# Kernel tuning notes

Measured on AMD Instinct MI355X. Metric: run time of the kernel, lower is better.

The kernel has to match this reference:

```python
"""One inference step of a hybrid streaming encoder (1 layer) for two request groups sharing weights.

Layer (pre-RMSNorm, adaLN shift/scale/gate from a per-sequence conditioning vector c):
  h   = RMSNorm(x) * (1 + scale1) + shift1
  z   = h @ w_in  (single combined input projection, columns partitioned among head groups)
        conv group  (512 ch, 8 channel groups): B, C, u   -> y_c = B * dwconv3_causal(C * u)
        diff-attn group (4 heads): q, k (two 64-d halves per head), v (128-d per head)
             o_h = (softmax(q1 k1^T/8 + alibi) - lambda * softmax(q2 k2^T/8 + alibi)) v
             o_h = RMSNorm_128(o_h) * (1 - lambda_init), block-causal chunk mask (CHUNK=64)
  x   = x + gate1 * (concat(y_c, o) @ w_o)
  h   = RMSNorm(x) * (1 + scale2) + shift2
  x   = x + gate2 * (relu(h @ w_mlp1) ** 2 @ w_mlp2)
  y   = RMSNorm_final(x)

Inputs:
  x_prompt (BATCH, SEQ, D_MODEL), x_sample (DEC_BATCH, DEC_SEQ, D_MODEL)
  cache_k (DEPTH, DEC_BATCH, PAST_LEN, N_ATT_HEADS, 2*DQK), cache_v (DEPTH, DEC_BATCH, PAST_LEN, N_ATT_HEADS, DV)
  state_conv (DEPTH, DEC_BATCH, CONV_K-1, CONV_CH)
  c_prompt (BATCH, D_MODEL), c_sample (DEC_BATCH, D_MODEL), then weights (leading DEPTH axis).
Output tuple:
  (y_prompt (BATCH, SEQ, D_MODEL),
   y_sample (DEC_BATCH, DEC_SEQ, D_MODEL),
   k_prompt (DEPTH, BATCH, SEQ, N_ATT_HEADS, 2*DQK), v_prompt (DEPTH, BATCH, SEQ, N_ATT_HEADS, DV),
   conv_prompt (DEPTH, BATCH, CONV_K-1, CONV_CH),
   k_sample (DEPTH, DEC_BATCH, DEC_SEQ, N_ATT_HEADS, 2*DQK), v_sample (DEPTH, DEC_BATCH, DEC_SEQ, N_ATT_HEADS, DV),
   conv_sample (DEPTH, DEC_BATCH, CONV_K-1, CONV_CH))
"""
import math
import jax, jax.numpy as jnp
from jax import lax

D_MODEL = 1024
BATCH = 8
SEQ = 8192
DEPTH = 1
DEC_BATCH = 32
DEC_SEQ = 32
PAST_LEN = 1024

CHUNK = 64
Q_BLOCK = 128
MIX_WIDTH = D_MODEL
CONV_CH = MIX_WIDTH // 2
CONV_K = 3
N_ATT_HEADS = 4
DV = (MIX_WIDTH - CONV_CH) // N_ATT_HEADS
DQK = DV // 2
D_FF = 4 * D_MODEL
EPS = 1e-5
NEG_INF = -1e30
ATT_QK = N_ATT_HEADS * 2 * DQK
ATT_V = N_ATT_HEADS * DV
IN_WIDTH = 3 * CONV_CH + 2 * ATT_QK + ATT_V
SPLITS = [CONV_CH, 2 * CONV_CH, 3 * CONV_CH, 3 * CONV_CH + ATT_QK, 3 * CONV_CH + 2 * ATT_QK]


def rmsnorm(x, g):
    xf = x.astype(jnp.float32)
    y = xf * lax.rsqrt(jnp.mean(xf * xf, axis=-1, keepdims=True) + EPS) * g.astype(jnp.float32)
    return y.astype(x.dtype)


def alibi_slopes(n_heads):
    return jnp.asarray([2.0 ** (-8.0 * (i + 1) / n_heads) for i in range(n_heads)], dtype=jnp.float32)


def lambda_init_fn(layer_idx):
    return 0.8 - 0.6 * math.exp(-0.3 * layer_idx)


def diff_attention(q, k, v, q_pos, k_pos, lam):
    """q (b,tq,H,2,DQK), k (b,tk,H,2,DQK), v (b,tk,H,DV), q_pos (tq,), k_pos (tk,) -> (b,tq,H,DV)."""
    b, tq = q.shape[0], q.shape[1]
    slopes = alibi_slopes(N_ATT_HEADS)
    scale = DQK ** -0.5
    vf = v.astype(jnp.float32)

    def attend(args):
        qb, pb = args
        dist = jnp.abs(pb[:, None] - k_pos[None, :]).astype(jnp.float32)
        allowed = (k_pos[None, :] // CHUNK) <= (pb[:, None] // CHUNK)
        bias = -slopes[:, None, None] * dist[None]
        s = jnp.einsum('bqhcd,bkhcd->bhcqk', qb, k).astype(jnp.float32) * scale + bias[None, :, None]
        s = jnp.where(allowed[None, None, None], s, NEG_INF)
        p = jax.nn.softmax(s, axis=-1)
        w = p[:, :, 0] - lam * p[:, :, 1]
        return jnp.einsum('bhqk,bkhe->bqhe', w, vf).astype(q.dtype)

    if tq > Q_BLOCK and tq % Q_BLOCK == 0:
        nb = tq // Q_BLOCK
        qb = jnp.swapaxes(q.reshape(b, nb, Q_BLOCK, N_ATT_HEADS, 2, DQK), 0, 1)
        pb = q_pos.reshape(nb, Q_BLOCK)
        o = lax.map(attend, (qb, pb))
        return jnp.swapaxes(o, 0, 1).reshape(b, tq, N_ATT_HEADS, DV)
    return attend((q, q_pos))


def token_mix(h, w_in, conv_w, lq1, lk1, lq2, lk2, subln_g, w_o, conv_past, k_past, v_past,
              q_pos, k_pos, lam_init):
    b, t, _ = h.shape
    z = h @ w_in
    bg, cg, u, q, k, v = jnp.split(z, SPLITS, axis=-1)
    uc = cg * u
    padded = jnp.concatenate([conv_past.astype(uc.dtype), uc], axis=1)
    conv = conv_w[0] * padded[:, 0:t] + conv_w[1] * padded[:, 1:t + 1] + conv_w[2] * padded[:, 2:t + 2]
    y_conv = bg * conv
    new_conv = padded[:, -(CONV_K - 1):]
    k_new = k.reshape(b, t, N_ATT_HEADS, 2 * DQK)
    v_new = v.reshape(b, t, N_ATT_HEADS, DV)
    if k_past is None:
        k_all, v_all = k_new, v_new
    else:
        k_all = jnp.concatenate([k_past.astype(k_new.dtype), k_new], axis=1)
        v_all = jnp.concatenate([v_past.astype(v_new.dtype), v_new], axis=1)
    lam = (jnp.exp(jnp.sum(lq1.astype(jnp.float32) * lk1.astype(jnp.float32)))
           - jnp.exp(jnp.sum(lq2.astype(jnp.float32) * lk2.astype(jnp.float32))) + lam_init)
    o = diff_attention(q.reshape(b, t, N_ATT_HEADS, 2, DQK),
                       k_all.reshape(b, -1, N_ATT_HEADS, 2, DQK), v_all, q_pos, k_pos, lam)
    o = rmsnorm(o, subln_g) * (1.0 - lam_init)
    y = jnp.concatenate([y_conv, o.reshape(b, t, ATT_V)], axis=-1) @ w_o
    return y, k_new, v_new, new_conv


def run_layer(x, c, l, lam_init, norm1_g, norm2_g, w_ada, b_ada, w_in, conv_w, lambda_q1, lambda_k1,
              lambda_q2, lambda_k2, subln_g, w_o, w_mlp1, w_mlp2, conv_past, k_past, v_past, q_pos, k_pos):
    mod = jax.nn.silu(c) @ w_ada[l] + b_ada[l]
    sh1, sc1, g1, sh2, sc2, g2 = [m[:, None, :] for m in jnp.split(mod, 6, axis=-1)]
    h = rmsnorm(x, norm1_g[l]) * (1.0 + sc1) + sh1
    mix, k_new, v_new, conv_new = token_mix(h, w_in[l], conv_w[l], lambda_q1[l], lambda_k1[l],
                                            lambda_q2[l], lambda_k2[l], subln_g[l], w_o[l],
                                            conv_past, k_past, v_past, q_pos, k_pos, lam_init)
    x = x + g1 * mix
    h = rmsnorm(x, norm2_g[l]) * (1.0 + sc2) + sh2
    x = x + g2 * (jnp.square(jax.nn.relu(h @ w_mlp1[l])) @ w_mlp2[l])
    return x, k_new, v_new, conv_new


def setup_inputs(seed: int = 0) -> dict:
    key = jax.random.key(seed)
    ks = jax.random.split(key, 24)
    f32 = jnp.float32
    nrm = lambda k, shape, s: jax.random.normal(k, shape, f32) * s
    return {
        "x_prompt": nrm(ks[0], (BATCH, SEQ, D_MODEL), 1.0),
        "x_sample": nrm(ks[1], (DEC_BATCH, DEC_SEQ, D_MODEL), 1.0),
        "cache_k": nrm(ks[2], (DEPTH, DEC_BATCH, PAST_LEN, N_ATT_HEADS, 2 * DQK), 1.0),
        "cache_v": nrm(ks[3], (DEPTH, DEC_BATCH, PAST_LEN, N_ATT_HEADS, DV), 1.0),
        "state_conv": nrm(ks[4], (DEPTH, DEC_BATCH, CONV_K - 1, CONV_CH), 1.0),
        "c_prompt": nrm(ks[5], (BATCH, D_MODEL), 1.0),
        "c_sample": nrm(ks[6], (DEC_BATCH, D_MODEL), 1.0),
        "norm1_g": 1.0 + nrm(ks[7], (DEPTH, D_MODEL), 0.02),
        "norm2_g": 1.0 + nrm(ks[8], (DEPTH, D_MODEL), 0.02),
        "w_ada": nrm(ks[9], (DEPTH, D_MODEL, 6 * D_MODEL), 0.5 * D_MODEL ** -0.5),
        "b_ada": nrm(ks[10], (DEPTH, 6 * D_MODEL), 0.01),
        "w_in": nrm(ks[11], (DEPTH, D_MODEL, IN_WIDTH), D_MODEL ** -0.5),
        "conv_w": nrm(ks[12], (DEPTH, CONV_K, CONV_CH), CONV_K ** -0.5),
        "lambda_q1": nrm(ks[13], (DEPTH, DQK), 0.1),
        "lambda_k1": nrm(ks[14], (DEPTH, DQK), 0.1),
        "lambda_q2": nrm(ks[15], (DEPTH, DQK), 0.1),
        "lambda_k2": nrm(ks[16], (DEPTH, DQK), 0.1),
        "subln_g": 1.0 + nrm(ks[17], (DEPTH, DV), 0.02),
        "w_o": nrm(ks[18], (DEPTH, MIX_WIDTH, D_MODEL), MIX_WIDTH ** -0.5),
        "w_mlp1": nrm(ks[19], (DEPTH, D_MODEL, D_FF), D_MODEL ** -0.5),
        "w_mlp2": nrm(ks[20], (DEPTH, D_FF, D_MODEL), D_FF ** -0.5),
        "final_g": 1.0 + nrm(ks[21], (D_MODEL,), 0.02),
    }


def reference(x_prompt, x_sample, cache_k, cache_v, state_conv, c_prompt, c_sample,
              norm1_g, norm2_g, w_ada, b_ada, w_in, conv_w, lambda_q1, lambda_k1, lambda_q2, lambda_k2,
              subln_g, w_o, w_mlp1, w_mlp2, final_g):
    b_p, t_p = x_prompt.shape[0], x_prompt.shape[1]
    t_s = x_sample.shape[1]
    past = cache_k.shape[2]
    pos_p = jnp.arange(t_p, dtype=jnp.int32)
    q_pos_s = past + jnp.arange(t_s, dtype=jnp.int32)
    k_pos_s = jnp.arange(past + t_s, dtype=jnp.int32)
    weights = (norm1_g, norm2_g, w_ada, b_ada, w_in, conv_w, lambda_q1, lambda_k1,
               lambda_q2, lambda_k2, subln_g, w_o, w_mlp1, w_mlp2)
    xp, xs = x_prompt, x_sample
    kp_l, vp_l, cp_l, ksl, vsl, csl = [], [], [], [], [], []
    for l in range(DEPTH):
        lam_init = lambda_init_fn(l)
        zero_pad = jnp.zeros((b_p, CONV_K - 1, CONV_CH), xp.dtype)
        xp, kp, vp, cp = run_layer(xp, c_prompt, l, lam_init, *weights, zero_pad, None, None, pos_p, pos_p)
        xs, kn, vn, cn = run_layer(xs, c_sample, l, lam_init, *weights, state_conv[l], cache_k[l], cache_v[l],
                                   q_pos_s, k_pos_s)
        kp_l.append(kp); vp_l.append(vp); cp_l.append(cp)
        ksl.append(kn); vsl.append(vn); csl.append(cn)
    y_prompt = rmsnorm(xp, final_g)
    y_sample = rmsnorm(xs, final_g)
    return (y_prompt, y_sample, jnp.stack(kp_l), jnp.stack(vp_l), jnp.stack(cp_l),
            jnp.stack(ksl), jnp.stack(vsl), jnp.stack(csl))
```

## Files before the change

### kernel.hip

```cpp
#include <hip/hip_runtime.h>
#include <hip/hip_cooperative_groups.h>
#include <cstdio>
#include <cstdint>
namespace cg = cooperative_groups;

constexpr int DM = 1024, NB_P = 8, T_P = 8192, NB_S = 32, T_S = 32, PAST = 1024;
constexpr int MP = NB_P * T_P, MS = NB_S * T_S, MT = MP + MS;
constexpr int INW = 3072, FF = 4096, HW = 512;
constexpr int KVS = 1088;
constexpr int KVROWS = MP + NB_S * KVS;
constexpr int NMOD = NB_P + NB_S;
constexpr float EPS = 1e-5f;
constexpr float LOG2E = 1.4426950408889634f;
constexpr float QSCALE = 0.125f * LOG2E;
constexpr size_t O_YP = 0, O_YS = (size_t)MP * DM, O_KP = O_YS + (size_t)MS * DM, O_VP = O_KP + (size_t)MP * HW, O_CP = O_VP + (size_t)MP * HW,
                 O_KS = O_CP + (size_t)NB_P * 2 * HW, O_VS = O_KS + (size_t)MS * HW, O_CS = O_VS + (size_t)MS * HW, O_END = O_CS + (size_t)NB_S * 2 * HW;

namespace pg8 {
#define PG8_LAS __attribute__((address_space(3)))
typedef unsigned short bf16_t;
typedef short bf16x8 __attribute__((ext_vector_type(8)));
typedef float f32x4 __attribute__((ext_vector_type(4)));
typedef unsigned u32x4 __attribute__((ext_vector_type(4)));
constexpr int BM = 256, BK = 64, HALF = 128, HTB = HALF * BK * 2  , STAGE_BYTES = 8 * HTB, NXCD = 8, WGM = 8;

__host__ __device__ __forceinline__ int lds_byte(int r, int c) { const int st = (r >> 4) * 2 + (c >> 5), rr = r & 15, cc = c & 31, ob = rr * 64 + cc * 2; return st * 1024 + (ob ^ (((ob >> 9) & 1) << 5)); }
__host__ __device__ __forceinline__ void stage_rc(int b, int& R, int& C) { const int st = b / 1024, sb = b % 1024, swz = sb ^ (((sb >> 9) & 1) << 5); R = (st >> 1) * 16 + swz / 64; C = (st & 1) * 32 + (swz % 64) / 2; }
__host__ __device__ __forceinline__ int perm32(int rho) { const int n = rho >> 4, i = rho & 15; return 8 * (i >> 2) + 4 * n + (i & 3); }

struct Unit { int pm, pn, k0; };
struct Gemm { const bf16_t* A; const bf16_t* Bt; int M, N, K, Kext; };

struct StaticOrder {
    int nM, nN, nwg, G, c;
    __host__ __device__ void init(int M, int N, int G_, int c_) { nM = M / BM; nN = N / BM; nwg = nM * nN; G = G_; c = c_; }
    __host__ __device__ bool next(int i, Unit& u) const {
        const long L = (long)i * G + c; if (L >= nwg) return false;
        int wgid = (int)L; { const int q = nwg / NXCD, r = nwg % NXCD, xcd = wgid % NXCD, off = wgid / NXCD; wgid = (xcd < r ? xcd * (q + 1) : r * (q + 1) + (xcd - r) * q) + off; }
        const int nig = WGM * nN, gid = wgid / nig, fm = gid * WGM, gsz = (nM - fm) < WGM ? (nM - fm) : WGM;
        u.pm = fm + ((wgid % nig) % gsz); u.pn = (wgid % nig) / gsz; u.k0 = 0; return true;
    }
    __device__ __forceinline__ void a_ready(const Unit&) const {}
    __device__ __forceinline__ void done(const Unit&) const {}
};

struct SplitOrder {
    int nM, nN, nS, ksz, G, c;
    __host__ __device__ bool next(int i, Unit& u) const { const int L = i * G + c; if (L >= nM * nN * nS) return false; u.pm = L % nM; u.pn = (L / nM) % nN; u.k0 = (L / (nM * nN)) * ksz; return true; }
    __device__ __forceinline__ void a_ready(const Unit&) const {}
    __device__ __forceinline__ void done(const Unit&) const {}
};

__device__ __forceinline__ unsigned cvt_pk_bf16(float lo, float hi) { unsigned r; asm volatile("v_cvt_pk_bf16_f32 %0, %1, %2" : "=v"(r) : "v"(lo), "v"(hi)); return r; }
__device__ __forceinline__ u32x4 pack8(f32x4 v0, f32x4 v1) { u32x4 w; w.x = cvt_pk_bf16(v0[0], v0[1]); w.y = cvt_pk_bf16(v0[2], v0[3]); w.z = cvt_pk_bf16(v1[0], v1[1]); w.w = cvt_pk_bf16(v1[2], v1[3]); return w; }

__device__ __forceinline__ float fq_sum(float v) {
    auto a = __builtin_amdgcn_permlane16_swap(__float_as_uint(v), __float_as_uint(v), false, false); v = __uint_as_float(a[0]) + __uint_as_float(a[1]);
    auto b = __builtin_amdgcn_permlane32_swap(__float_as_uint(v), __float_as_uint(v), false, false); return __uint_as_float(b[0]) + __uint_as_float(b[1]); }
struct EpiIn {
    static constexpr bool PERM = true, AFTER_DRAIN = false;
    bf16_t *BG, *CG, *UG, *QB, *KB, *VB; float* out; unsigned* maxbuf;
    __device__ __forceinline__ void operator()(const f32x4 (&acc)[2][2][4][2], const Unit& u, int wr, int wc, int fr, int fq) const {
        const int seg = u.pn >> 1, col0 = (u.pn & 1) * 256 + wc * 32 + 8 * fq, row0 = u.pm * BM + wr * 64 + fr;
        const bool smp = u.pm >= (MP / BM);
        if (!smp && (seg == 3 || seg == 4)) {
            const float sc2 = seg == 3 ? QSCALE * QSCALE : 1.f; float mx[2] = {0.f, 0.f};
#pragma unroll
            for (int ai = 0; ai < 2; ++ai)
#pragma unroll
                for (int m = 0; m < 4; ++m)
#pragma unroll
                    for (int bj = 0; bj < 2; ++bj) { const f32x4 v0 = acc[ai][bj][m][0], v1 = acc[ai][bj][m][1];
                        float ss = (v0[0] * v0[0] + v0[1] * v0[1]) + (v0[2] * v0[2] + v0[3] * v0[3]) + (v1[0] * v1[0] + v1[1] * v1[1]) + (v1[2] * v1[2] + v1[3] * v1[3]);
                        ss = fq_sum(ss); mx[bj] = fmaxf(mx[bj], ss * sc2); }
#pragma unroll
            for (int bj = 0; bj < 2; ++bj)
                if (fq == 0) atomicMax(maxbuf + (seg == 4 ? 128 : 0) + (u.pm >> 5) * 16 + (u.pn & 1) * 8 + bj * 4 + wc, __float_as_uint(mx[bj]));
        }
        if (seg < 4) {
            bf16_t* base = seg == 0 ? BG : seg == 1 ? CG : seg == 2 ? UG : QB; const float sc = seg == 3 ? QSCALE : 1.f;
#pragma unroll
            for (int ai = 0; ai < 2; ++ai)
#pragma unroll
                for (int m = 0; m < 4; ++m) { bf16_t* rowp = base + (size_t)(row0 + ai * HALF + m * 16) * HW + col0;
#pragma unroll
                    for (int bj = 0; bj < 2; ++bj) *(u32x4*)(rowp + bj * HALF) = pack8(acc[ai][bj][m][0] * sc, acc[ai][bj][m][1] * sc); }
        } else {
            bf16_t* kvb = seg == 4 ? KB : VB;
            float* ob = out + (smp ? (seg == 4 ? O_KS : O_VS) : (seg == 4 ? O_KP : O_VP));
#pragma unroll
            for (int ai = 0; ai < 2; ++ai)
#pragma unroll
                for (int m = 0; m < 4; ++m) { const int row = row0 + ai * HALF + m * 16; const int rs = row - MP;
                    const size_t orow = smp ? (size_t)rs : (size_t)row;
                    const size_t kvrow = smp ? (size_t)(MP + (rs >> 5) * KVS + PAST + (rs & 31)) : (size_t)row;
                    float* op = ob + orow * HW + col0; bf16_t* kp = kvb + kvrow * HW + col0;
#pragma unroll
                    for (int bj = 0; bj < 2; ++bj) { const f32x4 v0 = acc[ai][bj][m][0], v1 = acc[ai][bj][m][1];
                        __builtin_nontemporal_store(v0, (f32x4*)(op + bj * HALF)); __builtin_nontemporal_store(v1, (f32x4*)(op + bj * HALF + 4)); *(u32x4*)(kp + bj * HALF) = pack8(v0, v1); } }
        }
    }
};
struct EpiResGate {
    static constexpr bool PERM = true, AFTER_DRAIN = false;
    const float* res_p; const float* res_s; float* out; const float* gate;
    __device__ __forceinline__ void operator()(const f32x4 (&acc)[2][2][4][2], const Unit& u, int wr, int wc, int fr, int fq) const {
        const int col0 = u.pn * BM + wc * 32 + 8 * fq, row0 = u.pm * BM + wr * 64 + fr;
#pragma unroll
        for (int ai = 0; ai < 2; ++ai)
#pragma unroll
            for (int m = 0; m < 4; ++m) { const int row = row0 + ai * HALF + m * 16;
                const int mrow = row < MP ? (row >> 13) : NB_P + ((row - MP) >> 5);
                const float* rp = (row < MP ? res_p + (size_t)row * DM : res_s + (size_t)(row - MP) * DM) + col0;
                const float* gp = gate + (size_t)mrow * (6 * DM) + col0; float* op = out + (size_t)row * DM + col0;
#pragma unroll
                for (int bj = 0; bj < 2; ++bj) {
                    const f32x4 g0 = *(const f32x4*)(gp + bj * HALF), g1 = *(const f32x4*)(gp + bj * HALF + 4);
                    const f32x4 x0 = *(const f32x4*)(rp + bj * HALF), x1 = *(const f32x4*)(rp + bj * HALF + 4);
                    *(f32x4*)(op + bj * HALF) = x0 + g0 * acc[ai][bj][m][0]; *(f32x4*)(op + bj * HALF + 4) = x1 + g1 * acc[ai][bj][m][1]; }
                if (m & 1) asm volatile("" ::: "memory"); }
    }
};
struct EpiRelu2 {
// ... 173 lines not shown
            for (int b = 0; b < 2; ++b)
#pragma unroll
                for (int m = 0; m < 4; ++m)
#pragma unroll
                    for (int n = 0; n < 2; ++n) acc[a][b][m][n] = (f32x4){0.f, 0.f, 0.f, 0.f};
        cur = nxt; cA = nA; cB = nB; ++ui;
        if constexpr (ALIGN_EPI) { if (wr == 1) PG8_BAR; }
    }
    PG8_WAIT_V(0);
    if constexpr (!ALIGN_EPI) { if (wr == 0) PG8_BAR; }
    PG8_BAR;
    if constexpr (Epi::AFTER_DRAIN) { E.fused(acc, cur, wr, wc, fr, fq, lds, wid, lane); S.done(cur); }
#undef PG8_SA
#undef PG8_SB
#undef PG8_STAGE
#undef PG8_LDA
#undef PG8_LDB
#undef PG8_MMA
#undef PG8_WAIT_V
#undef PG8_WAIT_L
#undef PG8_BAR
#undef PG8_SCHED
}
}

namespace att {
#define ALAS __attribute__((address_space(3)))
typedef unsigned short bf16_t;
typedef short bf16x8 __attribute__((ext_vector_type(8)));
typedef short s16x4 __attribute__((ext_vector_type(4)));
typedef float f32x16 __attribute__((ext_vector_type(16)));
typedef float f32x4 __attribute__((ext_vector_type(4)));
typedef float f32x2_t __attribute__((ext_vector_type(2)));
typedef __bf16 bf16x2_t __attribute__((ext_vector_type(2)));
typedef unsigned u32x4 __attribute__((ext_vector_type(4)));
typedef unsigned u32x2 __attribute__((ext_vector_type(2)));
typedef short v4i16_t __attribute__((ext_vector_type(4)));
constexpr int TILE_B = 16384;
constexpr int STG_K = 0, STG_V = 2 * TILE_B, STG_B = 4 * TILE_B;
__device__ __forceinline__ int crow(int r, int h) { return (r & 3) + 8 * (r >> 2) + 4 * h; }
__device__ __forceinline__ unsigned cvtpk(float lo, float hi) { f32x2_t v = {lo, hi}; bf16x2_t b = __builtin_convertvector(v, bf16x2_t); return __builtin_bit_cast(unsigned, b); }
__device__ __forceinline__ float half_max(float v) { auto rr = __builtin_amdgcn_permlane32_swap(__float_as_uint(v), __float_as_uint(v), false, false); return fmaxf(__uint_as_float(rr[0]), __uint_as_float(rr[1])); }
__device__ __forceinline__ float half_sum(float v) { auto rr = __builtin_amdgcn_permlane32_swap(__float_as_uint(v), __float_as_uint(v), false, false); return __uint_as_float(rr[0]) + __uint_as_float(rr[1]); }
__device__ __forceinline__ s16x4 vtr(const ALAS unsigned char* p) { return __builtin_bit_cast(s16x4, __builtin_amdgcn_ds_read_tr16_b64_v4i16((ALAS v4i16_t*)p)); }

struct UnitDesc { const bf16_t* Q; const bf16_t* K; const bf16_t* V; bf16_t* O; int q0pos, nvalid, kv_len, s_hi, s_lo; float slope2; };

__device__ __forceinline__ void attn_unit(ALAS unsigned char* lds, const UnitDesc d, const float lam, const float* __restrict__ subg) {
    int tid = threadIdx.x; asm volatile("" : "+v"(tid));
    const int lane = tid & 63, w = __builtin_amdgcn_readfirstlane(tid >> 6), c = w >> 2, j = w & 3, r32 = lane & 31, hh = lane >> 5;
    const bool active = (32 * j < d.nvalid);
    const int qw0 = d.q0pos + 32 * j;
    const int td = active ? (qw0 >> 6) : -1;
    const int lrow = lane >> 4; const unsigned fsw = (((unsigned)lrow & 3u) << 2) | ((unsigned)w & 3u); const int gch = (int)(((unsigned)lane & 15u) ^ fsw);
    const bf16_t* kg = d.K + (size_t)(4 * w + lrow) * HW + gch * 8;
    const bf16_t* vg = d.V + (size_t)(4 * w + lrow) * HW + gch * 8;
#define ATT_DMA(s_, buf_) do { const size_t go_ = (size_t)(s_) * 128 * HW; ALAS unsigned char* lb_ = lds + (buf_) * STG_B + w * 1024; \
        _Pragma("unroll") for (int i_ = 0; i_ < 4; ++i_) { \
        __builtin_amdgcn_global_load_lds((const unsigned*)(kg + go_ + (size_t)i_ * 32 * HW), (ALAS unsigned*)(lb_ + STG_K + i_ * 8192), 16, 0, 0); \
        __builtin_amdgcn_global_load_lds((const unsigned*)(vg + go_ + (size_t)i_ * 32 * HW), (ALAS unsigned*)(lb_ + STG_V + i_ * 8192), 16, 0, 0); } } while (0)
    bf16x8 qf[4];
#pragma unroll
    for (int s = 0; s < 4; ++s) { if (active) qf[s] = *(const bf16x8*)(d.Q + (size_t)(32 * j + r32) * HW + c * 64 + 16 * s + 8 * hh); else qf[s] = (bf16x8){0, 0, 0, 0, 0, 0, 0, 0}; }
    unsigned koff[4];
    { const unsigned f = ((r32 & 3u) << 2) | ((r32 >> 2) & 3u);
#pragma unroll
      for (int s = 0; s < 4; ++s) koff[s] = 256u * r32 + 16u * (((unsigned)(8 * c + 2 * s + hh)) ^ f); }
    unsigned voff[2][4];
    { const unsigned qq = (lane & 15) >> 2, p = lane & 3, blk = (lane >> 4) & 1;
#pragma unroll
      for (int tt = 0; tt < 2; ++tt)
#pragma unroll
          for (int c4 = 0; c4 < 4; ++c4)
              voff[tt][c4] = 256u * (8 * tt + 4 * hh + qq) + 16u * ((((unsigned)c4 ^ qq) << 2) | (((2 * blk + (p >> 1)) ^ (unsigned)(2 * tt + hh)) & 3u)) + 8u * (p & 1); }
    float mref = 0.f, lsum = 0.f;
    f32x16 o[4];
#pragma unroll
    for (int c4 = 0; c4 < 4; ++c4)
#pragma unroll
        for (int i = 0; i < 16; ++i) o[c4][i] = 0.f;

    const int NI = d.s_hi - d.s_lo + 1;
    ATT_DMA(d.s_lo, 0);
    for (int it = 0; it < NI; ++it) {
        const int sg = d.s_lo + it;
        asm volatile("s_waitcnt vmcnt(0)" ::: "memory"); __syncthreads();
        if (it + 1 < NI) ATT_DMA(sg + 1, (it + 1) & 1);
        const ALAS unsigned char* Sb = lds + (it & 1) * STG_B;
#pragma unroll
        for (int tau = 0; tau < 2; ++tau) {
            const int t = 2 * sg + tau;
            if (t <= td) {
                const ALAS unsigned char* Kb = Sb + STG_K + tau * TILE_B; const ALAS unsigned char* Vb = Sb + STG_V + tau * TILE_B;
                f32x16 s0, s1;
                if (t == td) {
                    const int qpos = qw0 + r32; const float rc = d.slope2 * (float)r32 - mref;
#pragma unroll
                    for (int i = 0; i < 16; ++i) { const int k0 = 64 * t + crow(i, hh), k1 = k0 + 32;
                        const int d0 = qpos - k0, d1 = qpos - k1;
                        s0[i] = k0 < d.kv_len ? rc - d.slope2 * (float)(d0 < 0 ? -d0 : d0) : -1e30f;
                        s1[i] = k1 < d.kv_len ? rc - d.slope2 * (float)(d1 < 0 ? -d1 : d1) : -1e30f; }
                } else {
                    const float b0 = d.slope2 * (float)(64 * t - qw0 + 4 * hh) - mref, b1 = b0 + 32.f * d.slope2;
#pragma unroll
                    for (int i = 0; i < 16; ++i) { const float ci = (float)((i & 3) + 8 * (i >> 2)); s0[i] = __builtin_fmaf(d.slope2, ci, b0); s1[i] = __builtin_fmaf(d.slope2, ci, b1); }
                }
                bf16x8 kf[8];
#pragma unroll
                for (int s = 0; s < 4; ++s) { kf[2 * s] = *(const ALAS bf16x8*)(Kb + koff[s]); kf[2 * s + 1] = *(const ALAS bf16x8*)(Kb + koff[s] + 8192); }
                __builtin_amdgcn_sched_barrier(0);
#pragma unroll
                for (int s = 0; s < 4; ++s) {
                    s0 = __builtin_amdgcn_mfma_f32_32x32x16_bf16(kf[2 * s], qf[s], s0, 0, 0, 0);
                    s1 = __builtin_amdgcn_mfma_f32_32x32x16_bf16(kf[2 * s + 1], qf[s], s1, 0, 0, 0);
                }
                s16x4 vl[2][4], vh[2][4];
#define ATT_VLD(bsel_, ks_) do { _Pragma("unroll") for (int c4 = 0; c4 < 4; ++c4) { vl[bsel_][c4] = vtr(Vb + voff[0][c4] + 4096 * (ks_)); vh[bsel_][c4] = vtr(Vb + voff[1][c4] + 4096 * (ks_)); } } while (0)
                ATT_VLD(0, 0);
                __builtin_amdgcn_sched_barrier(0);
                float pm = 0.f, ps = 0.f;
#pragma unroll
                for (int i = 0; i < 16; ++i) { s0[i] = __builtin_amdgcn_exp2f(s0[i]); s1[i] = __builtin_amdgcn_exp2f(s1[i]); }
#pragma unroll
                for (int i = 0; i < 16; i += 2) pm = fmaxf(fmaxf(pm, fmaxf(s0[i], s0[i + 1])), fmaxf(s1[i], s1[i + 1]));
                if (__builtin_expect(__any(pm > 256.f), 0)) {
                    pm = half_max(pm);
                    const float dl = pm > 1.f ? ceilf(__builtin_amdgcn_logf(pm)) : 0.f, f = __builtin_amdgcn_exp2f(-dl);
                    mref += dl; lsum *= f;
#pragma unroll
                    for (int i = 0; i < 16; ++i) { s0[i] *= f; s1[i] *= f; }
#pragma unroll
                    for (int c4 = 0; c4 < 4; ++c4)
#pragma unroll
                        for (int i = 0; i < 16; ++i) o[c4][i] *= f;
                }
#pragma unroll
                for (int i = 0; i < 16; ++i) ps += s0[i] + s1[i];
                lsum += ps;
                bf16x8 pf[4];
#pragma unroll
                for (int s = 0; s < 2; ++s) {
                    u32x4 a, b;
                    a.x = cvtpk(s0[8 * s], s0[8 * s + 1]); a.y = cvtpk(s0[8 * s + 2], s0[8 * s + 3]); a.z = cvtpk(s0[8 * s + 4], s0[8 * s + 5]); a.w = cvtpk(s0[8 * s + 6], s0[8 * s + 7]);
                    b.x = cvtpk(s1[8 * s], s1[8 * s + 1]); b.y = cvtpk(s1[8 * s + 2], s1[8 * s + 3]); b.z = cvtpk(s1[8 * s + 4], s1[8 * s + 5]); b.w = cvtpk(s1[8 * s + 6], s1[8 * s + 7]);
                    pf[s] = __builtin_bit_cast(bf16x8, a); pf[2 + s] = __builtin_bit_cast(bf16x8, b);
                }
#pragma unroll
                for (int ks = 0; ks < 4; ++ks) {
                    if (ks < 3) ATT_VLD((ks + 1) & 1, ks + 1);
                    __builtin_amdgcn_sched_barrier(0);
#pragma unroll
                    for (int c4 = 0; c4 < 4; ++c4) {
                        const s16x4 lo = vl[ks & 1][c4], hi = vh[ks & 1][c4];
                        const bf16x8 vt = (bf16x8){lo[0], lo[1], lo[2], lo[3], hi[0], hi[1], hi[2], hi[3]};
                        o[c4] = __builtin_amdgcn_mfma_f32_32x32x16_bf16(vt, pf[ks], o[c4], 0, 0, 0);
                    }
                    __builtin_amdgcn_sched_barrier(0);
                }
#undef ATT_VLD
            }
        }
    }
    __syncthreads();
    const float ltot = half_sum(lsum), inv = active ? 1.f / ltot : 0.f;
    ALAS float* xch = (ALAS float*)lds + j * 4096;
    if (c == 1 && active) {
#pragma unroll
        for (int c4 = 0; c4 < 4; ++c4)
#pragma unroll
            for (int i = 0; i < 16; ++i) xch[(c4 * 16 + i) * 64 + lane] = o[c4][i] * inv;
    }
    __syncthreads();
    if (c == 0 && active) {
        float ss = 0.f;
#pragma unroll
        for (int c4 = 0; c4 < 4; ++c4)
#pragma unroll
            for (int i = 0; i < 16; ++i) { const float v = o[c4][i] * inv - lam * xch[(c4 * 16 + i) * 64 + lane]; o[c4][i] = v; ss += v * v; }
        ss = half_sum(ss);
        const float rs = 0.8f / sqrtf(ss * (1.f / 128.f) + EPS);
        bf16_t* op = d.O + (size_t)(32 * j + r32) * DM + 4 * hh;
#pragma unroll
        for (int c4 = 0; c4 < 4; ++c4)
#pragma unroll
            for (int g4 = 0; g4 < 4; ++g4) { const int dv0 = 32 * c4 + 8 * g4;
                const f32x4 g = *(const f32x4*)(subg + dv0 + 4 * hh);
                u32x2 pk; pk.x = cvtpk(o[c4][4 * g4] * rs * g[0], o[c4][4 * g4 + 1] * rs * g[1]); pk.y = cvtpk(o[c4][4 * g4 + 2] * rs * g[2], o[c4][4 * g4 + 3] * rs * g[3]);
                *(u32x2*)(op + dv0) = pk; }
    }
    __syncthreads();
}
#undef ATT_DMA
#undef ALAS
}

#define GAS __attribute__((address_space(1)))
#define LAS __attribute__((address_space(3)))
typedef unsigned short bf16;
typedef unsigned v4u __attribute__((ext_vector_type(4)));
typedef unsigned v2u __attribute__((ext_vector_type(2)));
typedef float f32x4 __attribute__((ext_vector_type(4)));
constexpr int NWAVES = 8, NTHREADS = 512;
constexpr int LDS_BYTES = 147456;
constexpr size_t MiB = 1u << 20;
constexpr size_t WS_MOD = 0;
constexpr size_t WS_QCTR = 1 * MiB + 16384, WS_MAXB = 1 * MiB + 32768;
constexpr size_t WS_BAR = 1 * MiB;
constexpr size_t WS_ROWSS = 1 * MiB + 65536;
constexpr size_t WS_SH2 = 30 * MiB;
constexpr size_t WS_BIAS2 = 26 * MiB;
constexpr size_t CTL_BYTES = 65536 + (size_t)MT * 4;
constexpr int MISC_OFF = 131072 + 320;
constexpr size_t WS_WIN = 2 * MiB, WS_WO = 8 * MiB, WS_W1 = 10 * MiB, WS_W2 = 18 * MiB;
constexpr size_t WS_XN = 32 * MiB;
constexpr size_t WS_HB = 192 * MiB;
constexpr size_t WS_BG = 192 * MiB, WS_CG = 257 * MiB, WS_UG = 322 * MiB, WS_QB = 387 * MiB;
constexpr size_t WS_KB = 452 * MiB, WS_VB = 550 * MiB;
constexpr size_t WS_MIX = 648 * MiB;
constexpr size_t WS_END = 778 * MiB;
static_assert((size_t)MT * HW * 2 <= 65 * MiB && (size_t)KVROWS * HW * 2 <= 98 * MiB && (size_t)MT * DM * 2 <= 130 * MiB && (size_t)MT * FF * 2 <= 520 * MiB, "ws map");

__device__ __forceinline__ unsigned f2bf(float f) { unsigned u = __builtin_bit_cast(unsigned, f); return (u + 0x7fffu + ((u >> 16) & 1u)) >> 16; }
__device__ __forceinline__ unsigned pk2(float lo, float hi) { return f2bf(lo) | (f2bf(hi) << 16); }
__device__ __forceinline__ float bflo(unsigned u) { return __builtin_bit_cast(float, u << 16); }
__device__ __forceinline__ float bfhi(unsigned u) { return __builtin_bit_cast(float, u & 0xffff0000u); }
__device__ __forceinline__ float wave_sum(float v) {
#pragma unroll
    for (int o = 1; o < 64; o <<= 1) v += __shfl_xor(v, o);
    return v;
}
#define LDS_WAIT() asm volatile("s_waitcnt lgkmcnt(0)" ::: "memory")

#define XB_TMO      128
#define XB_XCNT(j)  (256  + 64 * (j))
#define XB_XSUB(j)  (1280 + 64 * (j))
#define XB_XGEN(j)  (2304 + 64 * (j))
#define XB_TOP      3328
#define XB_TOPGEN   3392
#define XCD_BAR_WORDS 3456
#define XB_SPIN_CAP (1u << 18)

__device__ __forceinline__ unsigned xb_ld(unsigned* p)              { return __hip_atomic_load(p, __ATOMIC_RELAXED, __HIP_MEMORY_SCOPE_AGENT); }
__device__ __forceinline__ unsigned xb_add(unsigned* p, unsigned v) { return __hip_atomic_fetch_add(p, v, __ATOMIC_RELAXED, __HIP_MEMORY_SCOPE_AGENT); }
__device__ __forceinline__ unsigned xb_xcc_id() { return (unsigned)__builtin_amdgcn_s_getreg((3 << 11) | 20) & 0xFu; }
#define XB_SPIN(cond, bar) do { unsigned _sp = 0; while (cond) { __builtin_amdgcn_s_sleep(1); \
    if ((++_sp & 255u) == 0u) { if (xb_ld(&(bar)[XB_TMO])) break; if (_sp > XB_SPIN_CAP) { atomicAdd(&(bar)[XB_TMO], 1u); break; } } } } while (0)

struct XcdBarrier {
    unsigned* bar; unsigned x;
    volatile LAS unsigned* st;
};

__device__ __forceinline__ XcdBarrier xcd_barrier_post(unsigned* bar, volatile LAS unsigned* st) {
    XcdBarrier b; b.bar = bar; b.x = xb_xcc_id(); b.st = st;
    if (threadIdx.x == 0) (void)xb_add(&bar[XB_XCNT(b.x)], 1u);
    return b;
}
__device__ __forceinline__ void xcd_barrier_complete(unsigned* bar, unsigned x, unsigned& nloc, unsigned& nx) {
    const unsigned G = gridDim.x * gridDim.y * gridDim.z;
    unsigned sum, cnt, mine, sp = 0u;
    for (;;) {
        sum = 0u; cnt = 0u; mine = 0u;
#pragma unroll
        for (unsigned j = 0; j < 16; ++j) { const unsigned c = xb_ld(&bar[XB_XCNT(j)]); sum += c; cnt += (c > 0u) ? 1u : 0u; mine = (j == x) ? c : mine; }
        if (sum == G) break;
        __builtin_amdgcn_s_sleep(1);
        if ((++sp & 255u) == 0u) { if (xb_ld(&bar[XB_TMO])) break; if (sp > XB_SPIN_CAP) { atomicAdd(&bar[XB_TMO], 1u); break; } }
    }
    nloc = mine > 0u ? mine : 1u; nx = cnt > 0u ? cnt : 1u;
}

__device__ __forceinline__ void xcd_barrier(const XcdBarrier& b) {
    asm volatile("s_waitcnt vmcnt(0)" ::: "memory");
    __syncthreads();
    if (threadIdx.x == 0) {
// ... 68 lines not shown
    bf16 *XN = (bf16*)(ws + WS_XN), *HB = (bf16*)(ws + WS_HB), *BG = (bf16*)(ws + WS_BG), *CG = (bf16*)(ws + WS_CG), *UG = (bf16*)(ws + WS_UG), *QB = (bf16*)(ws + WS_QB);
    bf16 *KB = (bf16*)(ws + WS_KB), *VB = (bf16*)(ws + WS_VB), *MIX = (bf16*)(ws + WS_MIX);
    volatile LAS unsigned* MISC = (volatile LAS unsigned*)(lds + MISC_OFF);
    if (threadIdx.x < 32) MISC[threadIdx.x] = 0u;
    unsigned* barw = (unsigned*)(ws + WS_BAR);
    unsigned* qctr = (unsigned*)(ws + WS_QCTR); unsigned* maxbuf = (unsigned*)(ws + WS_MAXB);
    __syncthreads();
    const XcdBarrier bar = xcd_barrier_post(barw, MISC + 8);
#define GRID_SYNC() xcd_barrier(bar)
    if (a.never) grid.sync();

    { PHASE_IDS();
    if (bx < (6 * DM) / 64) {
        const int cb = bx * 64;
        LAS float* sl = (LAS float*)lds + wave * (64 * NMOD);
        float acc[NMOD];
#pragma unroll
        for (int r = 0; r < NMOD; ++r) acc[r] = 0.f;
        for (int half = 0; half < 2; ++half) {
            const int k0 = wave * 128 + half * 64;
            for (int idx = lane; idx < 64 * NMOD; idx += 64) { const int kk = idx & 63, r = idx >> 6;
                const float cv = r < NB_P ? a.c_p[r * DM + k0 + kk] : a.c_s[(r - NB_P) * DM + k0 + kk];
                sl[kk * NMOD + r] = cv / (1.f + __expf(-cv)); }
            LDS_WAIT(); asm volatile("" ::: "memory");
            for (int kk = 0; kk < 64; ++kk) {
                const float wv = a.w_ada[(size_t)(k0 + kk) * (6 * DM) + cb + lane];
                const LAS f32x4* sp = (const LAS f32x4*)(sl + kk * NMOD);
#pragma unroll
                for (int r4 = 0; r4 < NMOD / 4; ++r4) { const f32x4 sv = sp[r4]; acc[4 * r4] += sv.x * wv; acc[4 * r4 + 1] += sv.y * wv; acc[4 * r4 + 2] += sv.z * wv; acc[4 * r4 + 3] += sv.w * wv; }
            }
            LDS_WAIT(); asm volatile("" ::: "memory");
        }
        __syncthreads();
        LAS float* red = (LAS float*)lds;
#pragma unroll
        for (int r = 0; r < NMOD; ++r) red[(wave * NMOD + r) * 64 + lane] = acc[r];
        __syncthreads();
        for (int idx = tid; idx < NMOD * 64; idx += NTHREADS) { const int r = idx >> 6, cl = idx & 63; float s = a.b_ada[cb + cl];
#pragma unroll
            for (int w8 = 0; w8 < 8; ++w8) s += red[(w8 * NMOD + r) * 64 + cl];
            mod[(size_t)r * (6 * DM) + cb + cl] = s; }
        __syncthreads();
    }
    {
        LAS float* scr = (LAS float*)(lds + wave * 16384);
        constexpr int I_IN = (DM / 64) * (INW / 32), I_O = (DM / 64) * (DM / 32), I_1 = (DM / 64) * (FF / 32), I_2 = (FF / 64) * (DM / 32);
        constexpr int NITEMS = I_IN + I_O + I_1 + I_2;
        for (int it = gw; it < NITEMS; it += NGW) {
            int r = it;
            if (r < I_IN) { p0_transpose_item(a.w_in, DM, INW, Win_t, scr, r, lane); continue; } r -= I_IN;
            if (r < I_O) { p0_transpose_item(a.w_o, DM, DM, Wo_t, scr, r, lane); continue; } r -= I_O;
            if (r < I_1) { p0_transpose_item(a.w_mlp1, DM, FF, W1_t, scr, r, lane); continue; } r -= I_1;
            p0_transpose_item(a.w_mlp2, FF, DM, W2_t, scr, r, lane);
        }
        constexpr int NC = NB_S * PAST;
        for (int it = gw; it < 2 * NC; it += NGW) {
            const int which = it >= NC, r = which ? it - NC : it, b = r >> 10, t = r & 1023;
            const float* src = (which ? a.cache_v : a.cache_k) + (size_t)r * HW + lane * 8;
            const f32x4 v0 = *(const f32x4*)src, v1 = *(const f32x4*)(src + 4);
            v4u o; o.x = pk2(v0.x, v0.y); o.y = pk2(v0.z, v0.w); o.z = pk2(v1.x, v1.y); o.w = pk2(v1.z, v1.w);
            *(v4u*)((which ? VB : KB) + (size_t)(MP + b * KVS + t) * HW + lane * 8) = o;
        }
        for (int it = gw; it < 2 * NB_S * 32; it += NGW) {
            const int which = it >= NB_S * 32, r = which ? it - NB_S * 32 : it, b = r >> 5, t = PAST + T_S + (r & 31);
            *(v4u*)((which ? VB : KB) + (size_t)(MP + b * KVS + t) * HW + lane * 8) = (v4u){0u, 0u, 0u, 0u};
        }
    }
    }
    GRID_SYNC();

    { PHASE_IDS();
    if (gw < 256) { unsigned long long* o8 = (unsigned long long*)(SH2 + (size_t)gw * DM) + lane; const f32x4* sp = (const f32x4*)(mod + (size_t)(gw < NMOD ? gw : 0) * (6 * DM) + 3 * DM) + lane;
#pragma unroll
        for (int j = 0; j < 4; ++j) { f32x4 r = sp[64 * j]; if (gw >= NMOD) r = (f32x4){0.f, 0.f, 0.f, 0.f}; o8[64 * j] = (unsigned long long)pk2(r.x, r.y) | ((unsigned long long)pk2(r.z, r.w) << 32); } }
    for (int m = gw; m < MT; m += NGW) {
        const int mrow = m < MP ? (m >> 13) : NB_P + ((m - MP) >> 5);
        const float* xr = m < MP ? a.x_p + (size_t)m * DM : a.x_s + (size_t)(m - MP) * DM;
        const float* mr = mod + (size_t)mrow * (6 * DM);
        norm_mod_row(xr, a.norm1_g, mr + DM, mr, XN + (size_t)m * DM, lane);
    } }
    GRID_SYNC();

    {
        pg8::Gemm g{XN, Win_t, MT, INW, DM}; pg8::StaticOrder S; S.init(MT, INW, G, bx);
        pg8::EpiIn E{BG, CG, UG, QB, KB, VB, a.out, maxbuf};
        pg8::gemm_phase<pg8::EpiIn, pg8::StaticOrder, true, true>(lds, g, S, E);
    }
    GRID_SYNC();

    { PHASE_IDS();
        float lam;
        { float d1 = 0.f, d2 = 0.f; for (int i = 0; i < 64; ++i) { d1 += a.lq1[i] * a.lk1[i]; d2 += a.lq2[i] * a.lk2[i]; } lam = __expf(d1) - __expf(d2) + 0.2f; }
        constexpr int NQI = 256 + (NB_S * 4) / 8;
        int qi = (int)(bar.x & 7u);
        for (int nq = 0; nq < 8;) {
            if (tid == 0) MISC[0] = __hip_atomic_fetch_add(qctr + 64 * qi, 1u, __ATOMIC_RELAXED, __HIP_MEMORY_SCOPE_AGENT);
            __syncthreads();
            const int idx = (int)MISC[0];
            __syncthreads();
            if (idx >= NQI) { qi = (qi + 1) & 7; ++nq; continue; }
            att::UnitDesc d;
            if (idx < 256) {
                const int b = qi, h = 3 - (idx >> 6), qb = 63 - (idx & 63);
                const size_t row0 = (size_t)b * T_P + 128 * qb;
                d.Q = QB + row0 * HW + h * 128; d.K = KB + (size_t)b * T_P * HW + h * 128; d.V = VB + (size_t)b * T_P * HW + h * 128; d.O = MIX + row0 * DM + 512 + h * 128;
                d.q0pos = 128 * qb; d.nvalid = 128; d.kv_len = T_P; d.s_hi = qb; d.slope2 = LOG2E * exp2f(-2.f * (float)(h + 1));
                const unsigned* mq = maxbuf + b * 16 + h * 4; const unsigned* mk = mq + 128;
                const float B0 = sqrtf(__uint_as_float(mq[0]) * __uint_as_float(mk[0])) + sqrtf(__uint_as_float(mq[1]) * __uint_as_float(mk[1]));
                const float B1 = sqrtf(__uint_as_float(mq[2]) * __uint_as_float(mk[2])) + sqrtf(__uint_as_float(mq[3]) * __uint_as_float(mk[3]));
                const float Tn = 2.04f * fmaxf(B0, B1) + 160.f, X = ((float)d.q0pos - 127.f - Tn / d.slope2) * (1.f / 128.f);
                int slo = X > 0.f ? (int)floorf(X) : 0; d.s_lo = slo < qb ? slo : qb;
            } else {
                const int us = qi * ((NB_S * 4) / 8) + idx - 256, b = us >> 2, h = us & 3;
                const size_t row0 = (size_t)MP + b * T_S, kr0 = (size_t)MP + (size_t)b * KVS;
                d.Q = QB + row0 * HW + h * 128; d.K = KB + kr0 * HW + h * 128; d.V = VB + kr0 * HW + h * 128; d.O = MIX + row0 * DM + 512 + h * 128;
                d.q0pos = PAST; d.nvalid = T_S; d.kv_len = PAST + T_S; d.s_hi = (KVS / 64) / 2; d.s_lo = 0; d.slope2 = LOG2E * exp2f(-2.f * (float)(h + 1));
            }
            att::attn_unit(lds, d, lam, a.subln_g);
        }
        const int ch0 = lane * 8;
        float w0[8], w1[8], w2[8];
#pragma unroll
        for (int e = 0; e < 8; ++e) { w0[e] = a.conv_w[ch0 + e]; w1[e] = a.conv_w[HW + ch0 + e]; w2[e] = a.conv_w[2 * HW + ch0 + e]; }
        for (int r = gw; r < MT; r += NGW) {
            const bool smp = r >= MP; const int t = smp ? ((r - MP) & 31) : (r & (T_P - 1)), T = smp ? T_S : T_P, b = smp ? ((r - MP) >> 5) : (r >> 13);
            float uc[3][8];
#pragma unroll
            for (int k = 0; k < 3; ++k) {
                if (t - k >= 0) { const v4u cv = *(const v4u*)(CG + (size_t)(r - k) * HW + ch0), uv = *(const v4u*)(UG + (size_t)(r - k) * HW + ch0);
                    uc[k][0] = bflo(cv.x) * bflo(uv.x); uc[k][1] = bfhi(cv.x) * bfhi(uv.x); uc[k][2] = bflo(cv.y) * bflo(uv.y); uc[k][3] = bfhi(cv.y) * bfhi(uv.y);
                    uc[k][4] = bflo(cv.z) * bflo(uv.z); uc[k][5] = bfhi(cv.z) * bfhi(uv.z); uc[k][6] = bflo(cv.w) * bflo(uv.w); uc[k][7] = bfhi(cv.w) * bfhi(uv.w);
                } else if (smp) { const float* sp = a.state_conv + ((size_t)b * 2 + (2 + t - k)) * HW + ch0; const f32x4 s0 = *(const f32x4*)sp, s1 = *(const f32x4*)(sp + 4);
                    uc[k][0] = s0.x; uc[k][1] = s0.y; uc[k][2] = s0.z; uc[k][3] = s0.w; uc[k][4] = s1.x; uc[k][5] = s1.y; uc[k][6] = s1.z; uc[k][7] = s1.w;
                } else {
#pragma unroll
                    for (int e = 0; e < 8; ++e) uc[k][e] = 0.f; }
            }
            const v4u bv = *(const v4u*)(BG + (size_t)r * HW + ch0);
            float bb[8] = {bflo(bv.x), bfhi(bv.x), bflo(bv.y), bfhi(bv.y), bflo(bv.z), bfhi(bv.z), bflo(bv.w), bfhi(bv.w)};
            float y[8];
#pragma unroll
            for (int e = 0; e < 8; ++e) y[e] = bb[e] * (w0[e] * uc[2][e] + w1[e] * uc[1][e] + w2[e] * uc[0][e]);
            v4u o; o.x = pk2(y[0], y[1]); o.y = pk2(y[2], y[3]); o.z = pk2(y[4], y[5]); o.w = pk2(y[6], y[7]);
            *(v4u*)(MIX + (size_t)r * DM + ch0) = o;
            if (t >= T - 2) { float* cp = a.out + (smp ? O_CS : O_CP) + ((size_t)b * 2 + (t - (T - 2))) * HW + ch0;
                *(f32x4*)cp = (f32x4){uc[0][0], uc[0][1], uc[0][2], uc[0][3]}; *(f32x4*)(cp + 4) = (f32x4){uc[0][4], uc[0][5], uc[0][6], uc[0][7]}; }
        }
    }
    GRID_SYNC();

    {
        pg8::Gemm g{MIX, Wo_t, MT, DM, DM}; pg8::StaticOrder S; S.init(MT, DM, G, bx);
        pg8::EpiResGate2 E{a.x_p, a.x_s, a.out, mod + 2 * DM, mod + 4 * DM, a.norm2_g, XN, rowss};
        pg8::gemm_phase<pg8::EpiResGate2, pg8::StaticOrder, true, true>(lds, g, S, E);
        const int c2 = G >= 48 ? bx - 16 : bx;
        if (c2 >= 0 && c2 < 16) { pg8::Gemm gb{SH2, W1_t, 256, FF, DM, 0}; pg8::SplitOrder Sb{1, FF / 256, 1, 1, 16, c2};
            pg8::EpiPartial Eb{bias2, 1, 256, FF};
            pg8::gemm_phase<pg8::EpiPartial, pg8::SplitOrder, true, true>(lds, gb, Sb, Eb); }
    }
    GRID_SYNC();

    {
        pg8::Gemm g{XN, W1_t, MT, FF, DM}; pg8::StaticOrder S; S.init(MT, FF, G, bx);
        pg8::EpiRelu2N E{HB, FF, rowss, bias2};
        pg8::gemm_phase<pg8::EpiRelu2N, pg8::StaticOrder, true, true>(lds, g, S, E);
    }
    GRID_SYNC();
// ... 56 lines not shown
```

Before: 2.958 ms.

## Software-pipeline full attention KV stages and rotate input-GEMM column order

Peels the last (diagonal) KV stage out of the attention loop so every earlier stage takes a specialized path with no masking. In that path, QK MFMAs, exp2 softmax, V transposed LDS loads and PV MFMAs are interleaved with sched_group_barrier hints, so LDS reads and transcendental work overlap matrix ops. The running-max rescale becomes a rare branch taken only when values exceed a threshold. Separately, the input-projection GEMM rotates its N-tile order per group of M-tiles, so concurrent workgroups read different weight columns, at the cost of changed L2 reuse patterns.

New measurement: 2.903 ms. Within noise of the previous version (-1.9%).

```diff
diff --git a/kernel.hip b/kernel.hip
--- a/kernel.hip
+++ b/kernel.hip
@@ -32,13 +32,13 @@
 struct Gemm { const bf16_t* A; const bf16_t* Bt; int M, N, K, Kext; };
 
 struct StaticOrder {
-    int nM, nN, nwg, G, c;
-    __host__ __device__ void init(int M, int N, int G_, int c_) { nM = M / BM; nN = N / BM; nwg = nM * nN; G = G_; c = c_; }
+    int nM, nN, nwg, G, c, rot;
+    __host__ __device__ void init(int M, int N, int G_, int c_, int rot_ = 0) { nM = M / BM; nN = N / BM; nwg = nM * nN; G = G_; c = c_; rot = rot_; }
     __host__ __device__ bool next(int i, Unit& u) const {
         const long L = (long)i * G + c; if (L >= nwg) return false;
         int wgid = (int)L; { const int q = nwg / NXCD, r = nwg % NXCD, xcd = wgid % NXCD, off = wgid / NXCD; wgid = (xcd < r ? xcd * (q + 1) : r * (q + 1) + (xcd - r) * q) + off; }
         const int nig = WGM * nN, gid = wgid / nig, fm = gid * WGM, gsz = (nM - fm) < WGM ? (nM - fm) : WGM;
-        u.pm = fm + ((wgid % nig) % gsz); u.pn = (wgid % nig) / gsz; u.k0 = 0; return true;
+        u.pm = fm + ((wgid % nig) % gsz); u.pn = ((wgid % nig) / gsz + (rot ? ((gid >> 2) * 3) % nN : 0)) % nN; u.k0 = 0; return true;
     }
     __device__ __forceinline__ void a_ready(const Unit&) const {}
     __device__ __forceinline__ void done(const Unit&) const {}
@@ -378,10 +378,82 @@
 
     const int NI = d.s_hi - d.s_lo + 1;
     ATT_DMA(d.s_lo, 0);
-    for (int it = 0; it < NI; ++it) {
+    for (int it = 0; it + 1 < NI; ++it) {
         const int sg = d.s_lo + it;
         asm volatile("s_waitcnt vmcnt(0)" ::: "memory"); __syncthreads();
-        if (it + 1 < NI) ATT_DMA(sg + 1, (it + 1) & 1);
+        ATT_DMA(sg + 1, (it + 1) & 1);
+        const ALAS unsigned char* Sb = lds + (it & 1) * STG_B;
+#define ATT_SB() __builtin_amdgcn_sched_barrier(0)
+#define ATT_KLD(Kb_) do { _Pragma("unroll") for (int s = 0; s < 4; ++s) { kf[2 * s] = *(const ALAS bf16x8*)((Kb_) + koff[s]); kf[2 * s + 1] = *(const ALAS bf16x8*)((Kb_) + koff[s] + 8192); } } while (0)
+#define ATT_QK(x0_, x1_) do { _Pragma("unroll") for (int s = 0; s < 4; ++s) { x0_ = __builtin_amdgcn_mfma_f32_32x32x16_bf16(kf[2 * s], qf[s], x0_, 0, 0, 0); x1_ = __builtin_amdgcn_mfma_f32_32x32x16_bf16(kf[2 * s + 1], qf[s], x1_, 0, 0, 0); } } while (0)
+#define ATT_VLD2(bsel_, Vb_, ks_) do { _Pragma("unroll") for (int c4 = 0; c4 < 4; ++c4) { vl[bsel_][c4] = vtr((Vb_) + voff[0][c4] + 4096 * (ks_)); vh[bsel_][c4] = vtr((Vb_) + voff[1][c4] + 4096 * (ks_)); } } while (0)
+#define ATT_PVK(ks_, pf_) do { _Pragma("unroll") for (int c4 = 0; c4 < 4; ++c4) { const s16x4 lo = vl[(ks_) & 1][c4], hi = vh[(ks_) & 1][c4]; \
+            const bf16x8 vt = (bf16x8){lo[0], lo[1], lo[2], lo[3], hi[0], hi[1], hi[2], hi[3]}; o[c4] = __builtin_amdgcn_mfma_f32_32x32x16_bf16(vt, pf_[ks_], o[c4], 0, 0, 0); } } while (0)
+#define ATT_SOFTMAX(x0_, x1_, pf_) do { float ps_ = 0.f; \
+            _Pragma("unroll") for (int i = 0; i < 16; ++i) { x0_[i] = __builtin_amdgcn_exp2f(x0_[i]); x1_[i] = __builtin_amdgcn_exp2f(x1_[i]); } \
+            _Pragma("unroll") for (int i = 0; i < 16; i += 2) pm = fmaxf(fmaxf(pm, fmaxf(x0_[i], x0_[i + 1])), fmaxf(x1_[i], x1_[i + 1])); \
+            _Pragma("unroll") for (int i = 0; i < 16; ++i) ps_ += x0_[i] + x1_[i]; \
+            lsum += ps_; \
+            _Pragma("unroll") for (int s = 0; s < 2; ++s) { u32x4 a_, b_; \
+                a_.x = cvtpk(x0_[8 * s], x0_[8 * s + 1]); a_.y = cvtpk(x0_[8 * s + 2], x0_[8 * s + 3]); a_.z = cvtpk(x0_[8 * s + 4], x0_[8 * s + 5]); a_.w = cvtpk(x0_[8 * s + 6], x0_[8 * s + 7]); \
+                b_.x = cvtpk(x1_[8 * s], x1_[8 * s + 1]); b_.y = cvtpk(x1_[8 * s + 2], x1_[8 * s + 3]); b_.z = cvtpk(x1_[8 * s + 4], x1_[8 * s + 5]); b_.w = cvtpk(x1_[8 * s + 6], x1_[8 * s + 7]); \
+                pf_[s] = __builtin_bit_cast(bf16x8, a_); pf_[2 + s] = __builtin_bit_cast(bf16x8, b_); } } while (0)
+        if (active) {
+            const ALAS unsigned char* K0 = Sb + STG_K; const ALAS unsigned char* V0 = Sb + STG_V;
+            f32x16 a0, a1, b0, b1;
+            { const float c0 = d.slope2 * (float)(128 * sg - qw0 + 4 * hh) - mref, st = 32.f * d.slope2;
+#pragma unroll
+              for (int i = 0; i < 16; ++i) { const float ci = (float)((i & 3) + 8 * (i >> 2));
+                  a0[i] = __builtin_fmaf(d.slope2, ci, c0); a1[i] = __builtin_fmaf(d.slope2, ci, c0 + st); b0[i] = __builtin_fmaf(d.slope2, ci, c0 + 2.f * st); b1[i] = __builtin_fmaf(d.slope2, ci, c0 + 3.f * st); } }
+            bf16x8 kf[8]; s16x4 vl[2][4], vh[2][4]; bf16x8 pfA[4], pfB[4]; float pm = 0.f;
+            ATT_KLD(K0); ATT_SB();
+            ATT_QK(a0, a1);
+            ATT_KLD(K0 + TILE_B); ATT_SB();
+            ATT_QK(b0, b1);
+            ATT_SOFTMAX(a0, a1, pfA);
+#pragma unroll
+            for (int g = 0; g < 8; ++g) { __builtin_amdgcn_sched_group_barrier(0x008, 1, 0); __builtin_amdgcn_sched_group_barrier(0x400, 4, 0); __builtin_amdgcn_sched_group_barrier(0x002, 9, 0); }
+            ATT_SB();
+            ATT_VLD2(0, V0, 0); ATT_VLD2(1, V0, 1); ATT_SB();
+            float psB = 0.f;
+#define ATT_SM_CHUNK(k_) do { _Pragma("unroll") for (int i = 4 * (k_); i < 4 * (k_) + 4; ++i) { b0[i] = __builtin_amdgcn_exp2f(b0[i]); b1[i] = __builtin_amdgcn_exp2f(b1[i]); } \
+            pm = fmaxf(fmaxf(pm, fmaxf(b0[4 * (k_)], b0[4 * (k_) + 1])), fmaxf(b0[4 * (k_) + 2], b0[4 * (k_) + 3])); pm = fmaxf(fmaxf(pm, fmaxf(b1[4 * (k_)], b1[4 * (k_) + 1])), fmaxf(b1[4 * (k_) + 2], b1[4 * (k_) + 3])); \
+            psB += (b0[4 * (k_)] + b0[4 * (k_) + 1]) + (b0[4 * (k_) + 2] + b0[4 * (k_) + 3]) + (b1[4 * (k_)] + b1[4 * (k_) + 1]) + (b1[4 * (k_) + 2] + b1[4 * (k_) + 3]); } while (0)
+#define ATT_PIPE4() do { _Pragma("unroll") for (int g = 0; g < 4; ++g) { __builtin_amdgcn_sched_group_barrier(0x008, 1, 2); __builtin_amdgcn_sched_group_barrier(0x400, 2, 2); __builtin_amdgcn_sched_group_barrier(0x002, 4, 2); } } while (0)
+            ATT_PVK(0, pfA); ATT_SM_CHUNK(0); ATT_VLD2(0, V0, 2); ATT_PIPE4(); ATT_SB();
+            ATT_PVK(1, pfA); ATT_SM_CHUNK(1); ATT_VLD2(1, V0, 3); ATT_PIPE4(); ATT_SB();
+            ATT_PVK(2, pfA); ATT_SM_CHUNK(2); ATT_VLD2(0, V0 + TILE_B, 0); ATT_PIPE4(); ATT_SB();
+            ATT_PVK(3, pfA); ATT_SM_CHUNK(3); ATT_VLD2(1, V0 + TILE_B, 1);
+            lsum += psB;
+#pragma unroll
+            for (int s2 = 0; s2 < 2; ++s2) { u32x4 a_, b_;
+                a_.x = cvtpk(b0[8 * s2], b0[8 * s2 + 1]); a_.y = cvtpk(b0[8 * s2 + 2], b0[8 * s2 + 3]); a_.z = cvtpk(b0[8 * s2 + 4], b0[8 * s2 + 5]); a_.w = cvtpk(b0[8 * s2 + 6], b0[8 * s2 + 7]);
+                b_.x = cvtpk(b1[8 * s2], b1[8 * s2 + 1]); b_.y = cvtpk(b1[8 * s2 + 2], b1[8 * s2 + 3]); b_.z = cvtpk(b1[8 * s2 + 4], b1[8 * s2 + 5]); b_.w = cvtpk(b1[8 * s2 + 6], b1[8 * s2 + 7]);
+                pfB[s2] = __builtin_bit_cast(bf16x8, a_); pfB[2 + s2] = __builtin_bit_cast(bf16x8, b_); }
+#pragma unroll
+            for (int g = 0; g < 4; ++g) { __builtin_amdgcn_sched_group_barrier(0x008, 1, 3); __builtin_amdgcn_sched_group_barrier(0x400, 2, 3); __builtin_amdgcn_sched_group_barrier(0x002, 8, 3); }
+            ATT_SB();
+            ATT_PVK(0, pfB); ATT_VLD2(0, V0 + TILE_B, 2); ATT_SB();
+            ATT_PVK(1, pfB); ATT_VLD2(1, V0 + TILE_B, 3); ATT_SB();
+            ATT_PVK(2, pfB);
+            ATT_PVK(3, pfB);
+            ATT_SB();
+#undef ATT_SM_CHUNK
+#undef ATT_PIPE4
+            if (__builtin_expect(__any(pm > 256.f), 0)) {
+                pm = half_max(pm);
+                const float dl = pm > 1.f ? ceilf(__builtin_amdgcn_logf(pm)) : 0.f, f = __builtin_amdgcn_exp2f(-dl);
+                mref += dl; lsum *= f;
+#pragma unroll
+                for (int c4 = 0; c4 < 4; ++c4)
+#pragma unroll
+                    for (int i = 0; i < 16; ++i) o[c4][i] *= f;
+            }
+        }
+    }
+    {
+        const int it = NI - 1, sg = d.s_hi;
+        asm volatile("s_waitcnt vmcnt(0)" ::: "memory"); __syncthreads();
         const ALAS unsigned char* Sb = lds + (it & 1) * STG_B;
 #pragma unroll
         for (int tau = 0; tau < 2; ++tau) {
@@ -487,6 +559,12 @@
     __syncthreads();
 }
 #undef ATT_DMA
+#undef ATT_SB
+#undef ATT_KLD
+#undef ATT_QK
+#undef ATT_VLD2
+#undef ATT_PVK
+#undef ATT_SOFTMAX
 #undef ALAS
 }
 
@@ -721,7 +799,7 @@
     GRID_SYNC();
 
     {
-        pg8::Gemm g{XN, Win_t, MT, INW, DM}; pg8::StaticOrder S; S.init(MT, INW, G, bx);
+        pg8::Gemm g{XN, Win_t, MT, INW, DM}; pg8::StaticOrder S; S.init(MT, INW, G, bx, 1);
         pg8::EpiIn E{BG, CG, UG, QB, KB, VB, a.out, maxbuf};
         pg8::gemm_phase<pg8::EpiIn, pg8::StaticOrder, true, true>(lds, g, S, E);
     }
```
